# Optimization experiments

Measured on AMD Instinct MI355X. Metric: run time of the kernel, lower is better.

The kernel has to match this reference:

```python
import math
import jax, jax.numpy as jnp
from jax import lax
import numpy as np

D_MODEL = 2048
BATCH = 1
SEQ = 8192
DEPTH = 2
DEC_BATCH = 16
DEC_SEQ = 2048

PLE_DIM = 256
GRID_W = 64
QBLK = 128
N_BRANCH = 4
H_A = 4
DK_A = 64
DV_A = 128
H_B = 4
Q_RANK_B = 512
KV_RANK_B = 512
DN_B = 128
DR_B = 64
DV_B = 128
H_C = 4
KV_C = 2
DH_C = 128
H_D = 4
DH_D = 128
DILATIONS = ((128, 1), (512, 4), (2048, 16))
N_DIL = 3
BRANCH_W = 512
D_FF = 4 * D_MODEL
N_BUCKETS = 32
REL_MAX_DIST = 1024
N_BIAS_HEADS = H_A + N_DIL * H_D
ROPE_THETA = 10000.0
NORM_EPS = 1e-6
NEG_INF = -1e30
IN_SIZES = (H_A * 2 * DK_A, H_A * 2 * DK_A, H_A * DV_A,
            Q_RANK_B, KV_RANK_B, DR_B,
            H_C * DH_C, KV_C * DH_C, KV_C * DH_C,
            N_DIL * H_D * DH_D, H_D * DH_D, H_D * DH_D)
IN_SPLITS = tuple(int(s) for s in np.cumsum(IN_SIZES)[:-1])
IN_WIDTH = int(sum(IN_SIZES))


def rms_norm(x, g):
    xf = x.astype(jnp.float32)
    y = xf * lax.rsqrt(jnp.mean(xf * xf, axis=-1, keepdims=True) + NORM_EPS)
    return (y * g).astype(x.dtype)


def rel_bucket(rel):
    half = N_BUCKETS // 2
    exact = half // 2
    n = jnp.abs(rel)
    nf = jnp.maximum(n, 1).astype(jnp.float32)
    large = exact + (jnp.log(nf / exact) / math.log(REL_MAX_DIST / exact) * (half - exact)).astype(jnp.int32)
    large = jnp.minimum(large, half - 1)
    return jnp.where(rel > 0, half, 0) + jnp.where(n < exact, n, large)


def rope(x, pos):
    d = x.shape[-1]
    half = d // 2
    inv = jnp.power(ROPE_THETA, -2.0 * jnp.arange(half, dtype=jnp.float32) / d)
    ang = pos[:, None] * inv[None, :]
    cos = jnp.cos(ang)[:, None, :]
    sin = jnp.sin(ang)[:, None, :]
    x1 = x[..., :half].astype(jnp.float32)
    x2 = x[..., half:].astype(jnp.float32)
    return jnp.concatenate([x1 * cos - x2 * sin, x2 * cos + x1 * sin], axis=-1).astype(x.dtype)


def axial_rope(x, row, col):
    half = x.shape[-1] // 2
    return jnp.concatenate([rope(x[..., :half], row), rope(x[..., half:], col)], axis=-1)


def dense_attention(q, k, v, bias_tbl, scale):
    B, S, Hk, G, dk = q.shape
    T = k.shape[1]
    nb = S // QBLK
    qb = q.reshape(B, nb, QBLK, Hk, G, dk).transpose(1, 0, 2, 3, 4, 5)
    kpos = jnp.arange(T, dtype=jnp.int32)

    def one(args):
        qblk, idx = args
        s = jnp.einsum('bqhgd,bkhd->bhgqk', qblk, k, preferred_element_type=jnp.float32) * scale
        if bias_tbl is not None:
            qpos = idx * QBLK + jnp.arange(QBLK, dtype=jnp.int32)
            bucket = rel_bucket(kpos[None, :] - qpos[:, None])
            s = s + bias_tbl[bucket].transpose(2, 3, 0, 1)
        p = jax.nn.softmax(s, axis=-1)
        return jnp.einsum('bhgqk,bkhd->bqhgd', p.astype(v.dtype), v)

    o = lax.map(one, (qb, jnp.arange(nb, dtype=jnp.int32)))
    return o.transpose(1, 0, 2, 3, 4, 5).reshape(B, S, Hk, G, v.shape[-1])


def dilated_band_attention(q, k, v, window, dil, bias_tbl, scale):
    B, S, H, d = q.shape
    half = window // (2 * dil)
    L = S // dil
    nb = -(-L // half)
    Lp = nb * half

    def to_sub(x):
        return x.reshape(B, L, dil, H, x.shape[-1]).transpose(0, 2, 1, 3, 4)

    qs = jnp.pad(to_sub(q), ((0, 0), (0, 0), (0, Lp - L), (0, 0), (0, 0))).reshape(B, dil, nb, half, H, d)

    def key_blocks(x):
        xp = jnp.pad(to_sub(x), ((0, 0), (0, 0), (half, Lp - L + half), (0, 0), (0, 0)))
        xb = xp.reshape(B, dil, nb + 2, half, H, x.shape[-1])
        return jnp.concatenate([xb[:, :, :-2], xb[:, :, 1:-1], xb[:, :, 2:]], axis=3)

    kb = key_blocks(k)
    vb = key_blocks(v)
    s = jnp.einsum('brnqhd,brnkhd->brnhqk', qs, kb, preferred_element_type=jnp.float32) * scale
    qi = jnp.arange(half, dtype=jnp.int32)[:, None]
    kj = jnp.arange(3 * half, dtype=jnp.int32)[None, :]
    rel = kj - half - qi
    bias = bias_tbl[rel_bucket(rel * dil)].transpose(2, 0, 1)
    kpos = (jnp.arange(nb, dtype=jnp.int32)[:, None] - 1) * half + kj
    valid = (kpos >= 0) & (kpos < L)
    mask = (jnp.abs(rel) <= half)[None] & valid[:, None, :]
    s = jnp.where(mask[:, None], s + bias, NEG_INF)
    lse = jax.nn.logsumexp(s, axis=-1)
    p = jnp.exp(s - lse[..., None])
    o = jnp.einsum('brnhqk,brnkhd->brnqhd', p.astype(v.dtype), vb)
    o = o.reshape(B, dil, Lp, H, d)[:, :, :L].transpose(0, 2, 1, 3, 4).reshape(B, S, H, d)
    lse = lse.transpose(0, 1, 2, 4, 3).reshape(B, dil, Lp, H)[:, :, :L].transpose(0, 2, 1, 3).reshape(B, S, H)
    return o, lse


def diff_attention(aq, ak, av, q_g, k_g, lq1, lk1, lq2, lk2, out_g, bias_tbl, lam_init):
    B, S, _ = aq.shape
    q = rms_norm(aq.reshape(B, S, H_A, 2, DK_A), q_g)
    k = rms_norm(ak.reshape(B, S, H_A, 2, DK_A), k_g)
    v = av.reshape(B, S, H_A, DV_A)
    tbl = bias_tbl[:, :, None]
    o1 = dense_attention(q[:, :, :, 0, None], k[:, :, :, 0], v, tbl, DK_A ** -0.5)
    o2 = dense_attention(q[:, :, :, 1, None], k[:, :, :, 1], v, tbl, DK_A ** -0.5)
    lam = (jnp.exp(jnp.sum(lq1.astype(jnp.float32) * lk1.astype(jnp.float32)))
           - jnp.exp(jnp.sum(lq2.astype(jnp.float32) * lk2.astype(jnp.float32))) + lam_init)
    o = (o1 - lam.astype(o1.dtype) * o2)[:, :, :, 0]
    o = rms_norm(o, out_g) * (1.0 - lam_init)
    return o.reshape(B, S, H_A * DV_A)


def latent_attention(cq, ckv, kr, cq_g, ckv_g, w_uq, w_ukv, q_g, k_g, pos):
    B, S, _ = cq.shape
    q = (rms_norm(cq, cq_g) @ w_uq).reshape(B, S, H_B, DN_B + DR_B)
    kv = (rms_norm(ckv, ckv_g) @ w_ukv).reshape(B, S, H_B, DN_B + DV_B)
    k_nope = kv[..., :DN_B]
    v = kv[..., DN_B:]
    k = jnp.concatenate([k_nope, jnp.broadcast_to(kr[:, :, None, :], (B, S, H_B, DR_B))], axis=-1)
    q = rms_norm(q, q_g)
    k = rms_norm(k, k_g)
    q = jnp.concatenate([q[..., :DN_B], rope(q[..., DN_B:], pos)], axis=-1)
    k = jnp.concatenate([k[..., :DN_B], rope(k[..., DN_B:], pos)], axis=-1)
    o = dense_attention(q[:, :, :, None], k, v, None, (DN_B + DR_B) ** -0.5)
    return o.reshape(B, S, H_B * DV_B)


def axial_gqa(cq, ck, cv, q_g, k_g, row, col):
    B, S, _ = cq.shape
    q = axial_rope(rms_norm(cq.reshape(B, S, H_C, DH_C), q_g), row, col)
    k = axial_rope(rms_norm(ck.reshape(B, S, KV_C, DH_C), k_g), row, col)
    v = cv.reshape(B, S, KV_C, DH_C)
    o = dense_attention(q.reshape(B, S, KV_C, H_C // KV_C, DH_C), k, v, None, DH_C ** -0.5)
    return o.reshape(B, S, H_C * DH_C)


def dilated_mixture(dq, dk, dv, q_g, k_g, bias_tbl):
    B, S, _ = dq.shape
    q = rms_norm(dq.reshape(B, S, N_DIL, H_D, DH_D), q_g)
    k = rms_norm(dk.reshape(B, S, H_D, DH_D), k_g)
    v = dv.reshape(B, S, H_D, DH_D)
    outs = []
    lses = []
    for g, (window, dil) in enumerate(DILATIONS):
        o, l = dilated_band_attention(q[:, :, g], k, v, window, dil,
                                      bias_tbl[:, g * H_D:(g + 1) * H_D], DH_D ** -0.5)
        outs.append(o)
        lses.append(l)
    w = jax.nn.softmax(jnp.stack(lses), axis=0)
    o = jnp.einsum('gbsh,gbshd->bshd', w.astype(v.dtype), jnp.stack(outs))
    return o.reshape(B, S, H_D * DH_D)


def setup_inputs(seed: int = 0) -> dict:
    key = jax.random.key(seed)
    ks = iter(jax.random.split(key, 40))
    f32 = jnp.float32

    def nrm(shape, scale):
        return jax.random.normal(next(ks), shape, f32) * scale

    def gain(shape):
        return 1.0 + 0.1 * jax.random.normal(next(ks), shape, f32)

    return {
        'x_prompt': nrm((BATCH, SEQ, D_MODEL), 1.0),
        'x_sample': nrm((DEC_BATCH, DEC_SEQ, D_MODEL), 1.0),
        'p_prompt': nrm((DEPTH, BATCH, SEQ, PLE_DIM), 1.0),
        'p_sample': nrm((DEPTH, DEC_BATCH, DEC_SEQ, PLE_DIM), 1.0),
        'rel_bias': nrm((N_BUCKETS, N_BIAS_HEADS), 0.5),
        'norm_mix': gain((DEPTH, D_MODEL)),
        'w_in': nrm((DEPTH, D_MODEL, IN_WIDTH), D_MODEL ** -0.5),
        'a_q_norm': gain((DEPTH, DK_A)),
        'a_k_norm': gain((DEPTH, DK_A)),
        'a_lambda_q1': nrm((DEPTH, DK_A), 0.1),
        'a_lambda_k1': nrm((DEPTH, DK_A), 0.1),
        'a_lambda_q2': nrm((DEPTH, DK_A), 0.1),
        'a_lambda_k2': nrm((DEPTH, DK_A), 0.1),
        'a_out_norm': gain((DEPTH, DV_A)),
        'b_cq_norm': gain((DEPTH, Q_RANK_B)),
        'b_ckv_norm': gain((DEPTH, KV_RANK_B)),
        'b_w_uq': nrm((DEPTH, Q_RANK_B, H_B * (DN_B + DR_B)), Q_RANK_B ** -0.5),
        'b_w_ukv': nrm((DEPTH, KV_RANK_B, H_B * (DN_B + DV_B)), KV_RANK_B ** -0.5),
        'b_q_norm': gain((DEPTH, DN_B + DR_B)),
        'b_k_norm': gain((DEPTH, DN_B + DR_B)),
        'c_q_norm': gain((DEPTH, DH_C)),
        'c_k_norm': gain((DEPTH, DH_C)),
        'd_q_norm': gain((DEPTH, DH_D)),
        'd_k_norm': gain((DEPTH, DH_D)),
        'w_gate': nrm((DEPTH, N_BRANCH, D_MODEL, D_MODEL), D_MODEL ** -0.5),
        'w_branch': nrm((DEPTH, N_BRANCH, BRANCH_W, D_MODEL), BRANCH_W ** -0.5),
        'w_out': nrm((DEPTH, D_MODEL, D_MODEL), D_MODEL ** -0.5),
        'norm_ffn': gain((DEPTH, D_MODEL)),
        'w_ff1': nrm((DEPTH, D_MODEL, D_FF), D_MODEL ** -0.5),
        'w_ff2': nrm((DEPTH, D_FF, D_MODEL), D_FF ** -0.5),
        'norm_ple': gain((DEPTH, D_MODEL)),
        'w_ple_gate': nrm((DEPTH, D_MODEL, D_MODEL), D_MODEL ** -0.5),
        'w_ple_proj': nrm((DEPTH, PLE_DIM, D_MODEL), PLE_DIM ** -0.5),
    }


def reference(x_prompt, x_sample, p_prompt, p_sample, rel_bias, norm_mix, w_in,
# ... rest of the reference not shown
```

## Files before the change

kernel.hip:

```cpp
#include <hip/hip_runtime.h>
#include <hip/hip_cooperative_groups.h>
#include <cstdio>
#include <cstdint>
namespace cg = cooperative_groups;

#ifndef COOP
#define COOP 1
#endif
#ifndef ATTN_V2
#define ATTN_V2 1
#endif

#define LAS __attribute__((address_space(3)))
typedef unsigned short bf16_t;
typedef short bf16x8 __attribute__((ext_vector_type(8)));
typedef float f32x4 __attribute__((ext_vector_type(4)));
typedef float f32x16 __attribute__((ext_vector_type(16)));
typedef unsigned u32x4 __attribute__((ext_vector_type(4)));
typedef unsigned u32x2 __attribute__((ext_vector_type(2)));
typedef float f32x4u __attribute__((ext_vector_type(4), aligned(4)));

constexpr int DM = 2048, TALL = 40960, TP = 8192, SS = 2048;
constexpr int NP = 5120;
constexpr int TCM = 24576;
// ... 10 lines not shown
constexpr size_t WS_TABD = 384 * 1024;
constexpr size_t WS_W = 1 * MiB;
constexpr size_t WO_IN = 0;
constexpr size_t WO_INV = WO_IN + (size_t)NP * 2048 * 2;
constexpr size_t WO_G = WO_INV + (size_t)NVT * 2048 * 2;
constexpr size_t WO_B = WO_G + (size_t)8192 * 2048 * 2;
constexpr size_t WO_O = WO_B + (size_t)8192 * 512 * 2;
constexpr size_t WO_1 = WO_O + (size_t)2048 * 2048 * 2;
constexpr size_t WO_2 = WO_1 + (size_t)8192 * 2048 * 2;
constexpr size_t WO_PG = WO_2 + (size_t)2048 * 8192 * 2;
constexpr size_t WO_PP = WO_PG + (size_t)2048 * 2048 * 2;
constexpr size_t WO_UQ = WO_PP + (size_t)2048 * 256 * 2;
constexpr size_t WO_UKN = WO_UQ + (size_t)768 * 512 * 2;
constexpr size_t WO_UKV = WO_UKN + (size_t)512 * 512 * 2;
constexpr size_t WO_END = WO_UKV + (size_t)512 * 512 * 2;
static_assert(WO_END <= 148 * MiB, "weights");
constexpr size_t WS_H = WS_W + 148 * MiB;
constexpr size_t WS_R1 = WS_H + (size_t)TCM * 2048 * 2;
constexpr size_t R1_PROJ = 0;
constexpr size_t R1_VT = R1_PROJ + (size_t)TCM * NP * 2;
constexpr size_t R1_QB = R1_VT + (size_t)NVT * TCM * 2;
constexpr size_t R1_KB = R1_QB + (size_t)TCM * 768 * 2;
constexpr size_t R1_VTB = R1_KB + (size_t)TCM * 768 * 2;
constexpr size_t R1_END = R1_VTB + (size_t)512 * TCM * 2;
static_assert(R1_END >= (size_t)TCM * 8192 * 2, "Y / FFH overlay");
constexpr size_t WS_R2 = WS_R1 + R1_END;
constexpr size_t WS_R3 = WS_R2 + (size_t)TCM * 2048 * 4;
constexpr size_t WS_END = WS_R3 + (size_t)TCM * 2048 * 2;

constexpr int LDS_BYTES = 147456;

__device__ __forceinline__ unsigned cvt_pk_bf16(float lo, float hi) { unsigned r; asm volatile("v_cvt_pk_bf16_f32 %0, %1, %2" : "=v"(r) : "v"(lo), "v"(hi)); return r; }
__device__ __forceinline__ float bf_lo(unsigned u) { return __uint_as_float(u << 16); }
__device__ __forceinline__ float bf_hi(unsigned u) { return __uint_as_float(u & 0xffff0000u); }
__device__ __forceinline__ float wave_sum(float v) {
#pragma unroll
    for (int o = 1; o < 64; o <<= 1) v += __shfl_xor(v, o);
    return v;
}
__device__ __forceinline__ float sigmoidf_fast(float x) { return __builtin_amdgcn_rcpf(1.0f + __builtin_amdgcn_exp2f(-x * LOG2E)); }
__device__ __forceinline__ const float* xrow_ptr(const float* s0, const float* s1, int m) { return m < TP ? s0 + (size_t)m * DM : s1 + (size_t)(m - TP) * DM; }

namespace pg8 {
constexpr int BM = 256, BK = 64, HALF = 128, HTB = HALF * BK * 2, STAGE_BYTES = 8 * HTB, NXCD = 8, WGM = 8;
__host__ __device__ __forceinline__ int lds_byte(int r, int c) { const int st = (r >> 4) * 2 + (c >> 5), rr = r & 15, cc = c & 31, ob = rr * 64 + cc * 2; return st * 1024 + (ob ^ (((ob >> 9) & 1) << 5)); }
__host__ __device__ __forceinline__ void stage_rc(int b, int& R, int& C) { const int st = b / 1024, sb = b % 1024, swz = sb ^ (((sb >> 9) & 1) << 5); R = (st >> 1) * 16 + swz / 64; C = (st & 1) * 32 + (swz % 64) / 2; }
__host__ __device__ __forceinline__ int perm32(int rho) { const int n = rho >> 4, i = rho & 15; return 8 * (i >> 2) + 4 * n + (i & 3); }

struct Unit { int pm, pn; long aoff; };
struct Gemm { const bf16_t* A; const bf16_t* Bt; int lda, ldb, K; };

struct Order {
    int nM, nN, nwg, G, c, rep, adiv; long astep;
    __device__ void init(int nM_, int nN_, int G_, int c_, int rep_, int adiv_, long astep_) { nM = nM_; nN = nN_; nwg = nM * nN; G = G_; c = c_; rep = rep_; adiv = adiv_; astep = astep_; }
    __device__ bool next(int i, Unit& u) const {
        const int t = i / rep, sub = i - t * rep;
        const long L = (long)t * G + c; if (L >= nwg) return false;
        int wgid = (int)L; { const int q = nwg / NXCD, r = nwg % NXCD, xcd = wgid % NXCD, off = wgid / NXCD; wgid = (xcd < r ? xcd * (q + 1) : r * (q + 1) + (xcd - r) * q) + off; }
        const int nig = WGM * nN, gid = wgid / nig, fm = gid * WGM, gsz = (nM - fm) < WGM ? (nM - fm) : WGM;
        u.pm = fm + ((wgid % nig) % gsz); const int pn = (wgid % nig) / gsz; u.pn = pn + sub * nN; u.aoff = (long)(pn / adiv) * astep; return true;
    }
};

enum { EK_BF16 = 0, EK_SPLIT192 = 1, EK_RELU2 = 2, EK_GATE = 3, EK_RES = 4, EK_PLE = 5 };
struct Epi {
    static constexpr bool PERM = true;
    int kind; bf16_t* O; long ldc; const bf16_t* Y; float* part; const float* xs0; const float* xs1; float* xout; int m0;
    __device__ __forceinline__ void operator()(const f32x4 (&acc)[2][2][4][2], const Unit& u, int wr, int wc, int fr, int fq) const {
        const int row0 = u.pm * BM + wr * 64 + fr, col0 = u.pn * BM + wc * 32 + 8 * fq;
        if (kind <= EK_RELU2) {
#pragma unroll
            for (int ai = 0; ai < 2; ++ai)
#pragma unroll
                for (int m = 0; m < 4; ++m) { const int row = row0 + ai * HALF + m * 16;
#pragma unroll
                    for (int bj = 0; bj < 2; ++bj) { int col = col0 + bj * HALF; f32x4 v0 = acc[ai][bj][m][0], v1 = acc[ai][bj][m][1];
                        if (kind == EK_RELU2) {
#pragma unroll
                            for (int e = 0; e < 4; ++e) { float a = fmaxf(v0[e], 0.f), b = fmaxf(v1[e], 0.f); v0[e] = a * a; v1[e] = b * b; } }
                        if (kind == EK_SPLIT192) col = (col >> 7) * 192 + (col & 127);
                        u32x4 w; w.x = cvt_pk_bf16(v0[0], v0[1]); w.y = cvt_pk_bf16(v0[2], v0[3]); w.z = cvt_pk_bf16(v1[0], v1[1]); w.w = cvt_pk_bf16(v1[2], v1[3]);
                        *(u32x4*)(O + (size_t)row * ldc + col) = w; } }
        } else if (kind == EK_GATE) {
            const int b = col0 >> 11, cc = col0 & 2047;
#pragma unroll
            for (int ai = 0; ai < 2; ++ai)
#pragma unroll
                for (int m = 0; m < 4; ++m) { const int row = row0 + ai * HALF + m * 16;
#pragma unroll
                    for (int bj = 0; bj < 2; ++bj) { const int c = cc + bj * HALF; f32x4 v0 = acc[ai][bj][m][0], v1 = acc[ai][bj][m][1];
                        const u32x4 y = *(const u32x4*)(Y + (size_t)row * 8192 + (size_t)b * 2048 + c);
                        float* pp = part + (size_t)row * 2048 + c;
                        f32x4 p0 = (f32x4){0.f, 0.f, 0.f, 0.f}, p1 = p0;
                        if (b > 0) { p0 = *(const f32x4*)pp; p1 = *(const f32x4*)(pp + 4); }
                        p0[0] += sigmoidf_fast(v0[0]) * bf_lo(y.x); p0[1] += sigmoidf_fast(v0[1]) * bf_hi(y.x);
                        p0[2] += sigmoidf_fast(v0[2]) * bf_lo(y.y); p0[3] += sigmoidf_fast(v0[3]) * bf_hi(y.y);
                        p1[0] += sigmoidf_fast(v1[0]) * bf_lo(y.z); p1[1] += sigmoidf_fast(v1[1]) * bf_hi(y.z);
                        p1[2] += sigmoidf_fast(v1[2]) * bf_lo(y.w); p1[3] += sigmoidf_fast(v1[3]) * bf_hi(y.w);
                        if (b < 3) { *(f32x4*)pp = p0; *(f32x4*)(pp + 4) = p1; }
                        else { u32x4 w; w.x = cvt_pk_bf16(p0[0], p0[1]); w.y = cvt_pk_bf16(p0[2], p0[3]); w.z = cvt_pk_bf16(p1[0], p1[1]); w.w = cvt_pk_bf16(p1[2], p1[3]);
                            *(u32x4*)(O + (size_t)row * 2048 + c) = w; } } }
        } else {
#pragma unroll
            for (int ai = 0; ai < 2; ++ai)
#pragma unroll
                for (int m = 0; m < 4; ++m) { const int row = row0 + ai * HALF + m * 16; const int gm = m0 + row;
                    const float* xs = xrow_ptr(xs0, xs1, gm); float* xo = xout + (size_t)gm * DM;
#pragma unroll
                    for (int bj = 0; bj < 2; ++bj) { const int col = col0 + bj * HALF; f32x4 v0 = acc[ai][bj][m][0], v1 = acc[ai][bj][m][1];
                        const f32x4 x0 = *(const f32x4*)(xs + col), x1 = *(const f32x4*)(xs + col + 4);
                        if (kind == EK_PLE) { const u32x4 y = *(const u32x4*)(Y + (size_t)row * 2048 + col);
                            v0[0] = sigmoidf_fast(v0[0]) * bf_lo(y.x); v0[1] = sigmoidf_fast(v0[1]) * bf_hi(y.x); v0[2] = sigmoidf_fast(v0[2]) * bf_lo(y.y); v0[3] = sigmoidf_fast(v0[3]) * bf_hi(y.y);
                            v1[0] = sigmoidf_fast(v1[0]) * bf_lo(y.z); v1[1] = sigmoidf_fast(v1[1]) * bf_hi(y.z); v1[2] = sigmoidf_fast(v1[2]) * bf_lo(y.w); v1[3] = sigmoidf_fast(v1[3]) * bf_hi(y.w); }
                        *(f32x4*)(xo + col) = x0 + v0; *(f32x4*)(xo + col + 4) = x1 + v1; } }
        }
    }
};

template <bool ALIGN_EPI = true>
__device__ __forceinline__ void gemm_phase(LAS unsigned char* lds, const Gemm g, const Order& S, const Epi& E, const int tid) {
    const int wid = __builtin_amdgcn_readfirstlane(tid >> 6), lane = tid & 63, wr = wid >> 2, wc = wid & 3, fr = lane & 15, fq = lane >> 4;
    const int K = g.K, nt = K / BK;
    unsigned voffA[2], voffB[2];
#pragma unroll
    for (int i = 0; i < 2; ++i) { int R, C; stage_rc(tid * 16 + i * 8192, R, C); const int Rb = Epi::PERM ? ((R & ~31) + perm32(R & 31)) : R;
        voffA[i] = (unsigned)(R * g.lda + C) * 2u; voffB[i] = (unsigned)(Rb * g.ldb + C) * 2u; }
    const size_t kstep = (size_t)(BK * 2);
    const size_t hstA = (size_t)HALF * g.lda * 2, hstB = (size_t)HALF * g.ldb * 2;
    const size_t tstA = 2 * hstA, tstB = 2 * hstB;
    const unsigned ldsw = (unsigned)wid * 1024u;
    const int aoff = lds_byte(wr * 64 + fr, fq * 8), boff = lds_byte(wc * 32 + fr, fq * 8);
#define PG8_SA(b, h) (((b) * 2 + (h)) * HTB)
#define PG8_SB(b, h) ((4 + (b) * 2 + (h)) * HTB)
#define PG8_STAGE(bufoff, gbase, voff) do { _Pragma("unroll") for (int _i = 0; _i < 2; ++_i) \
        __builtin_amdgcn_global_load_lds((const unsigned*)((const char*)(gbase) + (voff)[_i]), (LAS unsigned*)(lds + (bufoff) + ldsw + _i * 8192), 16, 0, 0); } while (0)
#define PG8_LDA(dst, b, h) do { _Pragma("unroll") for (int m = 0; m < 4; ++m) _Pragma("unroll") for (int k = 0; k < 2; ++k) dst[m][k] = *(const LAS bf16x8*)(lds + PG8_SA(b, h) + aoff + m * 2048 + k * 1024); } while (0)
#define PG8_LDB(dst, b, h) do { _Pragma("unroll") for (int n = 0; n < 2; ++n) _Pragma("unroll") for (int k = 0; k < 2; ++k) dst[n][k] = *(const LAS bf16x8*)(lds + PG8_SB(b, h) + boff + n * 2048 + k * 1024); } while (0)
#define PG8_MMA(ai, bj, At, Bt) do { __builtin_amdgcn_s_setprio(1); _Pragma("unroll") for (int m = 0; m < 4; ++m) _Pragma("unroll") for (int n = 0; n < 2; ++n) _Pragma("unroll") for (int k = 0; k < 2; ++k) \
        acc[ai][bj][m][n] = __builtin_amdgcn_mfma_f32_16x16x32_bf16(Bt[n][k], At[m][k], acc[ai][bj][m][n], 0, 0, 0); __builtin_amdgcn_s_setprio(0); } while (0)
#define PG8_WAIT_V(n) asm volatile("s_waitcnt vmcnt(" #n ")" ::: "memory")
#define PG8_WAIT_L(n) asm volatile("s_waitcnt lgkmcnt(" #n ")" ::: "memory")
#define PG8_BAR __builtin_amdgcn_s_barrier()
#define PG8_SCHED __builtin_amdgcn_sched_barrier(0)
    Unit cur, nxt; int ui = 0;
    if (!S.next(0, cur)) return;
    f32x4 acc[2][2][4][2];
#pragma unroll
    for (int a = 0; a < 2; ++a)
#pragma unroll
        for (int b = 0; b < 2; ++b)
#pragma unroll
            for (int m = 0; m < 4; ++m)
#pragma unroll
                for (int n = 0; n < 2; ++n) acc[a][b][m][n] = (f32x4){0.f, 0.f, 0.f, 0.f};
    bf16x8 At[4][2], B0[2][2], B1[2][2];
    const char* cA = (const char*)g.A + (size_t)cur.pm * tstA + cur.aoff; const char* cB = (const char*)g.Bt + (size_t)cur.pn * tstB;
    PG8_STAGE(PG8_SB(0, 0), cB, voffB); PG8_STAGE(PG8_SB(0, 1), cB + hstB, voffB); PG8_STAGE(PG8_SA(0, 0), cA, voffA); PG8_STAGE(PG8_SA(0, 1), cA + hstA, voffA);
    if (wr == 1) PG8_BAR;
    PG8_WAIT_V(2); PG8_BAR;
    PG8_STAGE(PG8_SB(1, 0), cB + kstep, voffB); PG8_STAGE(PG8_SA(1, 0), cA + kstep, voffA); PG8_STAGE(PG8_SB(1, 1), cB + hstB + kstep, voffB);
    PG8_WAIT_V(6); PG8_BAR;
    for (;;) {
        const bool has_next = S.next(ui + 1, nxt);
        const char* nA = has_next ? (const char*)g.A + (size_t)nxt.pm * tstA + nxt.aoff : cA; const char* nB = has_next ? (const char*)g.Bt + (size_t)nxt.pn * tstB : cB;
        for (int t = 0; t < nt; t += 2) {
            const bool last = (t == nt - 2);
            const char* a1 = cA + (size_t)(t + 1) * kstep;
            const char* a2 = last ? nA : cA + (size_t)(t + 2) * kstep; const char* b2 = last ? nB : cB + (size_t)(t + 2) * kstep;
            const char* a3 = a2 + kstep; const char* b3 = b2 + kstep;
            PG8_LDB(B0, 0, 0); PG8_LDB(B1, 0, 1); PG8_SCHED; PG8_LDA(At, 0, 0); PG8_STAGE(PG8_SA(1, 1), a1 + hstA, voffA);
            PG8_WAIT_V(8); PG8_WAIT_L(0); PG8_BAR; PG8_MMA(0, 0, At, B0); PG8_MMA(0, 1, At, B1); PG8_BAR; PG8_SCHED;
            PG8_LDA(At, 0, 1); PG8_STAGE(PG8_SB(0, 0), b2, voffB); PG8_STAGE(PG8_SB(0, 1), b2 + hstB, voffB); PG8_STAGE(PG8_SA(0, 0), a2, voffA);
            PG8_WAIT_V(8); PG8_WAIT_L(0); PG8_BAR; PG8_MMA(1, 0, At, B0); PG8_MMA(1, 1, At, B1); PG8_BAR; PG8_SCHED;
            PG8_LDB(B0, 1, 0); PG8_LDB(B1, 1, 1); PG8_SCHED; PG8_LDA(At, 1, 0); PG8_STAGE(PG8_SA(0, 1), a2 + hstA, voffA);
            PG8_WAIT_V(8); PG8_WAIT_L(0); PG8_BAR; PG8_MMA(0, 0, At, B0); PG8_MMA(0, 1, At, B1); PG8_BAR; PG8_SCHED;
            PG8_LDA(At, 1, 1); PG8_STAGE(PG8_SB(1, 0), b3, voffB); PG8_STAGE(PG8_SB(1, 1), b3 + hstB, voffB); PG8_STAGE(PG8_SA(1, 0), a3, voffA);
            PG8_WAIT_V(8); PG8_WAIT_L(0); PG8_BAR; PG8_MMA(1, 0, At, B0); PG8_MMA(1, 1, At, B1); PG8_BAR; PG8_SCHED;
        }
        if constexpr (ALIGN_EPI) { if (wr == 0) PG8_BAR; }
        E(acc, cur, wr, wc, fr, fq);
        if (!has_next) break;
#pragma unroll
        for (int a = 0; a < 2; ++a)
#pragma unroll
            for (int b = 0; b < 2; ++b)
#pragma unroll
                for (int m = 0; m < 4; ++m)
#pragma unroll
                    for (int n = 0; n < 2; ++n) acc[a][b][m][n] = (f32x4){0.f, 0.f, 0.f, 0.f};
        cur = nxt; cA = nA; cB = nB; ++ui;
        if constexpr (ALIGN_EPI) { if (wr == 1) PG8_BAR; }
    }
    PG8_WAIT_V(0);
    if constexpr (!ALIGN_EPI) { if (wr == 0) PG8_BAR; }
    PG8_BAR;
#undef PG8_SA
#undef PG8_SB
#undef PG8_STAGE
#undef PG8_LDA
#undef PG8_LDB
#undef PG8_MMA
#undef PG8_WAIT_V
#undef PG8_WAIT_L
#undef PG8_BAR
#undef PG8_SCHED
}
}

struct Args { const float* in[33]; float* out; unsigned char* ws; int ph_lo, ph_hi; };
enum { I_XP = 0, I_XS, I_PP, I_PS, I_RELB, I_NMIX, I_WIN, I_AQN, I_AKN, I_ALQ1, I_ALK1, I_ALQ2, I_ALK2, I_AON, I_BCQN, I_BCKVN, I_BWUQ, I_BWUKV, I_BQN, I_BKN,
       I_CQN, I_CKN, I_DQN, I_DKN, I_WG, I_WB, I_WO, I_NFFN, I_W1, I_W2, I_NPLE, I_WPG, I_WPP };

__device__ __forceinline__ int rel_bucket(int rel) {
    const int n = rel < 0 ? -rel : rel;
    const float nf = (float)(n > 1 ? n : 1);
    int large = 8 + (int)(logf(nf / 8.0f) / 4.852030263919617f * 8.0f);
    large = large < 15 ? large : 15;
    return (rel > 0 ? 16 : 0) + (n < 8 ? n : large);
}
__device__ __forceinline__ void build_tables(const float* relb, float* tabA, float* tabD, int gtid, int gthreads) {
    for (int i = gtid; i < 4 * TABA_N; i += gthreads) { const int h = i / TABA_N, d = i % TABA_N - TABA_OFF; tabA[i] = relb[rel_bucket(d) * 16 + h] * LOG2E; }
    for (int i = gtid; i < 12 * TABD_N; i += gthreads) { const int gh = i / TABD_N, d = i % TABD_N - TABD_OFF; const int g = gh >> 2; const int dil = g == 0 ? 1 : (g == 1 ? 4 : 16);
        const int ad = d < 0 ? -d : d; const bool ok = (ad % dil == 0) && (ad <= 64 * dil);
        tabD[i] = ok ? relb[rel_bucket(d) * 16 + 4 + gh] * LOG2E : -1e30f; }
}
__device__ __forceinline__ void transpose_item(const float* W, int N, int k0, int n0, bf16_t* dst, int K, LAS float* scr, int lane) {
#pragma unroll 8
    for (int i = 0; i < 32; ++i) { const int kk = 2 * i + (lane >> 5); scr[kk * 33 + (lane & 31)] = W[(size_t)(k0 + kk) * N + n0 + (lane & 31)]; }
    asm volatile("s_waitcnt lgkmcnt(0)" ::: "memory");
    const int c = lane & 7;
#pragma unroll
    for (int j = 0; j < 4; ++j) { const int n = (lane >> 3) + 8 * j; const LAS float* s = scr + (8 * c) * 33 + n;
        u32x4 o; o.x = cvt_pk_bf16(s[0 * 33], s[1 * 33]); o.y = cvt_pk_bf16(s[2 * 33], s[3 * 33]); o.z = cvt_pk_bf16(s[4 * 33], s[5 * 33]); o.w = cvt_pk_bf16(s[6 * 33], s[7 * 33]);
        *(u32x4*)(dst + (size_t)n * K + k0 + 8 * c) = o; }
    asm volatile("s_waitcnt lgkmcnt(0)" ::: "memory");
}
__device__ __forceinline__ int win_row(int n0) {
    if (n0 < 512) return PC_AQ + n0;
    if (n0 < 1024) return PC_AK + (n0 - 512);
    if (n0 < 1536) return -(0 + (n0 - 1024) + 1);
    if (n0 < 2048) return PC_BCQ + (n0 - 1536);
    if (n0 < 2560) return PC_BCKV + (n0 - 2048);
    if (n0 < 2624) return PC_BKR + (n0 - 2560);
    if (n0 < 3136) return PC_CQ + (n0 - 2624);
    if (n0 < 3392) return PC_CK + (n0 - 3136);
    if (n0 < 3648) return -(512 + (n0 - 3392) + 1);
    if (n0 < 5184) return PC_DQ + (n0 - 3648);
    if (n0 < 5696) return PC_DK + (n0 - 5184);
    return -(768 + (n0 - 5696) + 1);
}
__device__ __forceinline__ void convert_weights(const Args& a, int layer, unsigned char* W, LAS float* scr, int gw, int ngw, int lane) {
    constexpr int I_IN = 32 * 194, I_G = 4 * 32 * 64, I_B = 4 * 8 * 64, I_O = 32 * 64, I_1 = 32 * 256, I_2 = 128 * 64, I_PG = 32 * 64, I_PPn = 4 * 64, I_UQ = 8 * 24, I_UKV = 8 * 32;
    constexpr int NIT = I_IN + I_G + I_B + I_O + I_1 + I_2 + I_PG + I_PPn + I_UQ + I_UKV;
    for (int it = gw; it < NIT; it += ngw) {
        int r = it;
        if (r < I_IN) { const int kb = r / 194, nb = r % 194; const int dr = win_row(nb * 32);
            bf16_t* dst = dr >= 0 ? (bf16_t*)(W + WO_IN) + (size_t)dr * 2048 : (bf16_t*)(W + WO_INV) + (size_t)(-dr - 1) * 2048;
            transpose_item(a.in[I_WIN] + (size_t)layer * 2048 * 6208, 6208, kb * 64, nb * 32, dst, 2048, scr, lane); continue; } r -= I_IN;
        if (r < I_G) { const int b = r / 2048, q = r % 2048, kb = q / 64, nb = q % 64;
            transpose_item(a.in[I_WG] + ((size_t)layer * 4 + b) * 2048 * 2048, 2048, kb * 64, nb * 32, (bf16_t*)(W + WO_G) + ((size_t)b * 2048 + nb * 32) * 2048, 2048, scr, lane); continue; } r -= I_G;
        if (r < I_B) { const int b = r / 512, q = r % 512, kb = q / 64, nb = q % 64;
            transpose_item(a.in[I_WB] + ((size_t)layer * 4 + b) * 512 * 2048, 2048, kb * 64, nb * 32, (bf16_t*)(W + WO_B) + ((size_t)b * 2048 + nb * 32) * 512, 512, scr, lane); continue; } r -= I_B;
        if (r < I_O) { const int kb = r / 64, nb = r % 64;
            transpose_item(a.in[I_WO] + (size_t)layer * 2048 * 2048, 2048, kb * 64, nb * 32, (bf16_t*)(W + WO_O) + (size_t)(nb * 32) * 2048, 2048, scr, lane); continue; } r -= I_O;
        if (r < I_1) { const int kb = r / 256, nb = r % 256;
            transpose_item(a.in[I_W1] + (size_t)layer * 2048 * 8192, 8192, kb * 64, nb * 32, (bf16_t*)(W + WO_1) + (size_t)(nb * 32) * 2048, 2048, scr, lane); continue; } r -= I_1;
        if (r < I_2) { const int kb = r / 64, nb = r % 64;
            transpose_item(a.in[I_W2] + (size_t)layer * 8192 * 2048, 2048, kb * 64, nb * 32, (bf16_t*)(W + WO_2) + (size_t)(nb * 32) * 8192, 8192, scr, lane); continue; } r -= I_2;
        if (r < I_PG) { const int kb = r / 64, nb = r % 64;
            transpose_item(a.in[I_WPG] + (size_t)layer * 2048 * 2048, 2048, kb * 64, nb * 32, (bf16_t*)(W + WO_PG) + (size_t)(nb * 32) * 2048, 2048, scr, lane); continue; } r -= I_PG;
        if (r < I_PPn) { const int kb = r / 64, nb = r % 64;
            transpose_item(a.in[I_WPP] + (size_t)layer * 256 * 2048, 2048, kb * 64, nb * 32, (bf16_t*)(W + WO_PP) + (size_t)(nb * 32) * 256, 256, scr, lane); continue; } r -= I_PPn;
        if (r < I_UQ) { const int kb = r / 24, nb = r % 24;
            transpose_item(a.in[I_BWUQ] + (size_t)layer * 512 * 768, 768, kb * 64, nb * 32, (bf16_t*)(W + WO_UQ) + (size_t)(nb * 32) * 512, 512, scr, lane); continue; } r -= I_UQ;
        { const int kb = r / 32, nb = r % 32; const int n0 = nb * 32, h = n0 >> 8, j0 = n0 & 255;
            bf16_t* dst = j0 < 128 ? (bf16_t*)(W + WO_UKN) + (size_t)(h * 128 + j0) * 512 : (bf16_t*)(W + WO_UKV) + (size_t)(h * 128 + j0 - 128) * 512;
            transpose_item(a.in[I_BWUKV] + (size_t)layer * 512 * 1024, 1024, kb * 64, n0, dst, 512, scr, lane); }
    }
}

__device__ __forceinline__ void norm_row(const float* x, const float* g, bf16_t* out, int lane) {
    f32x4 v[8]; float s = 0.f;
#pragma unroll
    for (int j = 0; j < 8; ++j) { v[j] = *(const f32x4*)(x + 4 * lane + 256 * j); s += (v[j][0] * v[j][0] + v[j][1] * v[j][1]) + (v[j][2] * v[j][2] + v[j][3] * v[j][3]); }
    const float rs = 1.0f / sqrtf(wave_sum(s) * (1.0f / 2048.0f) + EPS);
#pragma unroll
    for (int j = 0; j < 8; ++j) { const f32x4 gg = *(const f32x4*)(g + 4 * lane + 256 * j);
        u32x2 w; w.x = cvt_pk_bf16(v[j][0] * rs * gg[0], v[j][1] * rs * gg[1]); w.y = cvt_pk_bf16(v[j][2] * rs * gg[2], v[j][3] * rs * gg[3]);
        *(u32x2*)(out + 4 * lane + 256 * j) = w; }
}
__device__ __forceinline__ void load8(const bf16_t* p, float (&f)[8]) { const u32x4 v = *(const u32x4*)p; f[0] = bf_lo(v.x); f[1] = bf_hi(v.x); f[2] = bf_lo(v.y); f[3] = bf_hi(v.y); f[4] = bf_lo(v.z); f[5] = bf_hi(v.z); f[6] = bf_lo(v.w); f[7] = bf_hi(v.w); }
__device__ __forceinline__ void store8(bf16_t* p, const float (&f)[8]) { u32x4 w; w.x = cvt_pk_bf16(f[0], f[1]); w.y = cvt_pk_bf16(f[2], f[3]); w.z = cvt_pk_bf16(f[4], f[5]); w.w = cvt_pk_bf16(f[6], f[7]); *(u32x4*)p = w; }
template <int GRP> __device__ __forceinline__ void norm8(float (&f)[8], const float* g, float scale, int lane) {
    float s = 0.f;
#pragma unroll
    for (int e = 0; e < 8; ++e) s += f[e] * f[e];
#pragma unroll
    for (int o = 1; o < GRP; o <<= 1) s += __shfl_xor(s, o);
    const float rs = scale / sqrtf(s * (1.0f / (GRP * 8)) + EPS);
    const int gi = (lane & (GRP - 1)) * 8;
#pragma unroll
    for (int e = 0; e < 8; ++e) f[e] = f[e] * rs * g[gi + e];
}
__device__ __forceinline__ float rope_inv(int i) { return __builtin_amdgcn_exp2f(-(float)i * (13.287712379549449f / 32.0f)) * 0.15915494309189535f; }
__device__ __forceinline__ void sincos_rev(float rev, float& sn, float& cs) { rev -= rintf(rev); sn = __builtin_amdgcn_sinf(rev); cs = __builtin_amdgcn_cosf(rev); }
__device__ __forceinline__ void axial_rope8(float (&f)[8], float rowpos, float colpos, int lane) {
    const int j = lane & 15, hf = j >> 3, jj = j & 7; const float pos = hf ? colpos : rowpos; const float sgn = jj < 4 ? -1.f : 1.f; const int i0 = 8 * (jj & 3);
#pragma unroll
    for (int e = 0; e < 8; ++e) { const float pv = __shfl_xor(f[e], 4); float sn, cs; sincos_rev(pos * rope_inv(i0 + e), sn, cs); f[e] = f[e] * cs + sgn * pv * sn; }
}
__device__ __forceinline__ void post1_row(const Args& a, int layer, bf16_t* P, int tseq, int lane) {
    float f[8];
    const float sA = 0.125f * LOG2E, sC = 0.08838834764831845f * LOG2E;
    load8(P + PC_AQ + 8 * lane, f); norm8<8>(f, a.in[I_AQN] + layer * 64, sA, lane); store8(P + PC_AQ + 8 * lane, f);
    load8(P + PC_AK + 8 * lane, f); norm8<8>(f, a.in[I_AKN] + layer * 64, 1.f, lane); store8(P + PC_AK + 8 * lane, f);
    load8(P + PC_BCQ + 8 * lane, f); norm8<64>(f, a.in[I_BCQN] + layer * 512, 1.f, lane); store8(P + PC_BCQ + 8 * lane, f);
    load8(P + PC_BCKV + 8 * lane, f); norm8<64>(f, a.in[I_BCKVN] + layer * 512, 1.f, lane); store8(P + PC_BCKV + 8 * lane, f);
    const float rowpos = (float)(tseq >> 6), colpos = (float)(tseq & 63);
    load8(P + PC_CQ + 8 * lane, f); norm8<16>(f, a.in[I_CQN] + layer * 128, sC, lane); axial_rope8(f, rowpos, colpos, lane); store8(P + PC_CQ + 8 * lane, f);
    { const int l2 = lane & 31; load8(P + PC_CK + 8 * l2, f); norm8<16>(f, a.in[I_CKN] + layer * 128, 1.f, lane); axial_rope8(f, rowpos, colpos, lane); if (lane < 32) store8(P + PC_CK + 8 * l2, f); }
#pragma unroll
    for (int p = 0; p < 3; ++p) { load8(P + PC_DQ + 512 * p + 8 * lane, f); norm8<16>(f, a.in[I_DQN] + layer * 128, sC, lane); store8(P + PC_DQ + 512 * p + 8 * lane, f); }
    load8(P + PC_DK + 8 * lane, f); norm8<16>(f, a.in[I_DKN] + layer * 128, 1.f, lane); store8(P + PC_DK + 8 * lane, f);
}
__device__ __forceinline__ void mla_norm_rope(float (&f)[8], float (&r)[4], const float* g, float scale, float pos, int lane) {
    const int j = lane & 15;
    float s = 0.f;
#pragma unroll
    for (int e = 0; e < 8; ++e) s += f[e] * f[e];
#pragma unroll
    for (int e = 0; e < 4; ++e) s += r[e] * r[e];
#pragma unroll
    for (int o = 1; o < 16; o <<= 1) s += __shfl_xor(s, o);
    const float rs = scale / sqrtf(s * (1.0f / 192.0f) + EPS);
#pragma unroll
    for (int e = 0; e < 8; ++e) f[e] = f[e] * rs * g[8 * j + e];
#pragma unroll
    for (int e = 0; e < 4; ++e) r[e] = r[e] * rs * g[128 + 4 * j + e];
    const float sgn = j < 8 ? -1.f : 1.f; const int i0 = 4 * (j & 7);
#pragma unroll
    for (int e = 0; e < 4; ++e) { const float pv = __shfl_xor(r[e], 8); float sn, cs; sincos_rev(pos * rope_inv(i0 + e), sn, cs); r[e] = r[e] * cs + sgn * pv * sn; }
}
__device__ __forceinline__ void post2_row(const Args& a, int layer, bf16_t* Q, bf16_t* Kr, const bf16_t* P, int tseq, int lane) {
// ... 334 lines not shown
                q0 = q - row0; }
            else { u -= c3; S = SS;
                if (u < c4) { mixer = 1; q0 = (u % 8) * 256; head = (u / 8) % 4; row0 = npr * TP + (u / 32) * SS; }
                else if (u < c4 + c5) { u -= c4; mixer = 2; q0 = (u % 8) * 256; head = (u / 8) % 4; row0 = npr * TP + (u / 32) * SS; }
                else { u -= c4 + c5; mixer = 0; q0 = (u % 16) * 128; head = (u / 16) % 4; row0 = npr * TP + (u / 64) * SS; } } }
        attn2_unit(a, B, layer, mixer, head, row0, S, q0, tid, lane, wave, lds);
    }
}

__global__ void __launch_bounds__(512, 2) mega(Args a) {
    extern __shared__ __attribute__((aligned(16))) unsigned char lds_raw[];
    LAS unsigned char* lds = (LAS unsigned char*)lds_raw;
    const int G = gridDim.x, bx = blockIdx.x;
    unsigned char* ws = a.ws;
    unsigned* ctl = (unsigned*)(ws + WS_CTL);
    float* tabA = (float*)(ws + WS_TABA); float* tabD = (float*)(ws + WS_TABD);
    unsigned char* W = ws + WS_W;
    bf16_t* H = (bf16_t*)(ws + WS_H);
    bf16_t* PROJ = (bf16_t*)(ws + WS_R1 + R1_PROJ); bf16_t* VT = (bf16_t*)(ws + WS_R1 + R1_VT); bf16_t* QB = (bf16_t*)(ws + WS_R1 + R1_QB);
    bf16_t* KB = (bf16_t*)(ws + WS_R1 + R1_KB); bf16_t* VTB = (bf16_t*)(ws + WS_R1 + R1_VTB);
    bf16_t* Y = (bf16_t*)(ws + WS_R1); bf16_t* FFH = (bf16_t*)(ws + WS_R1);
    bf16_t* BR = (bf16_t*)(ws + WS_R2); float* PART = (float*)(ws + WS_R2); bf16_t* U = (bf16_t*)(ws + WS_R2);
    bf16_t* MERGED = (bf16_t*)(ws + WS_R3); bf16_t* P16 = (bf16_t*)(ws + WS_R3);
    cg::grid_group grid = cg::this_grid();

    for (int pid = a.ph_lo; pid < a.ph_hi; ++pid) {
        int tid = threadIdx.x; asm volatile("" : "+v"(tid));
        const int lane = tid & 63, wave = __builtin_amdgcn_readfirstlane(tid >> 6);
        const int gw = bx * 8 + wave, ngw = G * 8;
        const int layer = pid / 31, q = pid % 31;
        if (q == 0) {
            if (layer == 0) build_tables(a.in[I_RELB], tabA, tabD, bx * 512 + tid, G * 512);
#ifndef NO_CONV
            convert_weights(a, layer, W, (LAS float*)(lds + wave * 16384), gw, ngw, lane);
#endif
        } else {
            const int chunk = (q - 1) / 15, k = (q - 1) % 15 + 1;
            const int m0 = chunk == 0 ? 0 : 16384, TC = chunk == 0 ? 16384 : 24576, nMt = TC / 256;
            const float* xs0 = layer == 0 ? a.in[I_XP] : a.out; const float* xs1 = layer == 0 ? a.in[I_XS] : a.out + (size_t)TP * DM;
#ifdef NO_ROWS
            if (0) {
#else
            if (k == 1 || k == 10 || k == 13) {
#endif
                if (k == 1 || k == 10) { if (k == 10) { xs0 = a.out; xs1 = a.out + (size_t)TP * DM; }
                    const float* g = (k == 1 ? a.in[I_NMIX] : a.in[I_NFFN]) + layer * DM;
                    for (int r = gw; r < TC; r += ngw) norm_row(xrow_ptr(xs0, xs1, m0 + r), g, H + (size_t)r * DM, lane);
                } else {
                    const float* g = a.in[I_NPLE] + layer * DM;
                    for (int r = gw; r < TC; r += ngw) { const int m = m0 + r; norm_row(a.out + (size_t)m * DM, g, H + (size_t)r * DM, lane);
                        const float* pr = m < TP ? a.in[I_PP] + ((size_t)layer * TP + m) * 256 : a.in[I_PS] + ((size_t)layer * 32768 + (m - TP)) * 256;
                        const f32x4 v = *(const f32x4*)(pr + 4 * lane); u32x2 w; w.x = cvt_pk_bf16(v[0], v[1]); w.y = cvt_pk_bf16(v[2], v[3]); *(u32x2*)(P16 + (size_t)r * 256 + 4 * lane) = w; }
                }
#ifdef NO_ROWS
            } else if (0) {
#else
            } else if (k == 3 || k == 5) {
#endif
                for (int r = gw; r < TC; r += ngw) { const int m = m0 + r; const int tseq = m < TP ? m : (m - TP) % SS;
                    if (k == 3) post1_row(a, layer, PROJ + (size_t)r * NP, tseq, lane);
                    else post2_row(a, layer, QB + (size_t)r * 768, KB + (size_t)r * 768, PROJ + (size_t)r * NP, tseq, lane); }
            } else if (k == 6) {
                AttnBufs B{PROJ, VT, QB, KB, VTB, BR, tabA, tabD};
#ifndef NO_ATTN
                #if ATTN_V2
                attn2_phase(a, B, layer, chunk, ctl + 64 * (layer * 2 + chunk), tid, lane, wave, lds);
#else
                attn_phase(a, B, layer, chunk, ctl + 64 * (layer * 2 + chunk), lane, (LAS float*)(lds + wave * 16384));
#endif
#endif
            } else {
                const int njobs = (k == 2) ? 2 : (k == 4 ? 3 : 1);
                int coff = 0;
                for (int j = 0; j < njobs; ++j) {
                    pg8::Gemm g; pg8::Epi E; int nM = nMt, nN = 8, rep = 1, adiv = 1 << 30; long astep = 0;
                    E.kind = pg8::EK_BF16; E.O = nullptr; E.ldc = 0; E.Y = nullptr; E.part = nullptr; E.xs0 = xs0; E.xs1 = xs1; E.xout = a.out; E.m0 = m0;
                    g.A = H; g.Bt = (const bf16_t*)(W + WO_IN); g.lda = 2048; g.ldb = 2048; g.K = 2048;
                    if (k == 2 && j == 0) { nN = NP / 256; E.O = PROJ; E.ldc = NP; }
                    else if (k == 2) { g.A = (const bf16_t*)(W + WO_INV); g.Bt = H; nM = NVT / 256; nN = nMt; E.O = VT; E.ldc = TCM; }
                    else if (k == 4 && j == 0) { g.A = PROJ + PC_BCQ; g.lda = NP; g.Bt = (const bf16_t*)(W + WO_UQ); g.ldb = 512; g.K = 512; nN = 3; E.O = QB; E.ldc = 768; }
                    else if (k == 4 && j == 1) { g.A = PROJ + PC_BCKV; g.lda = NP; g.Bt = (const bf16_t*)(W + WO_UKN); g.ldb = 512; g.K = 512; nN = 2; E.kind = pg8::EK_SPLIT192; E.O = KB; E.ldc = 768; }
                    else if (k == 4) { g.A = (const bf16_t*)(W + WO_UKV); g.lda = 512; g.Bt = PROJ + PC_BCKV; g.ldb = NP; g.K = 512; nM = 2; nN = nMt; E.O = VTB; E.ldc = TCM; }
                    else if (k == 7) { g.A = BR; g.Bt = (const bf16_t*)(W + WO_B); g.ldb = 512; g.K = 512; nN = 32; adiv = 8; astep = 1024; E.O = Y; E.ldc = 8192; }
                    else if (k == 8) { g.Bt = (const bf16_t*)(W + WO_G); rep = 4; E.kind = pg8::EK_GATE; E.O = MERGED; E.Y = Y; E.part = PART; }
                    else if (k == 9) { g.A = MERGED; g.Bt = (const bf16_t*)(W + WO_O); E.kind = pg8::EK_RES; }
                    else if (k == 11) { g.Bt = (const bf16_t*)(W + WO_1); nN = 32; E.kind = pg8::EK_RELU2; E.O = FFH; E.ldc = 8192; }
                    else if (k == 12) { g.A = FFH; g.lda = 8192; g.Bt = (const bf16_t*)(W + WO_2); g.ldb = 8192; g.K = 8192; E.kind = pg8::EK_RES; E.xs0 = a.out; E.xs1 = a.out + (size_t)TP * DM; }
                    else if (k == 14) { g.A = P16; g.lda = 256; g.Bt = (const bf16_t*)(W + WO_PP); g.ldb = 256; g.K = 256; E.O = U; E.ldc = 2048; }
                    else { g.Bt = (const bf16_t*)(W + WO_PG); E.kind = pg8::EK_PLE; E.Y = U; E.xs0 = a.out; E.xs1 = a.out + (size_t)TP * DM; }
                    pg8::Order S; S.init(nM, nN, G, (bx + G - coff) % G, rep, adiv, astep);
#ifndef NO_GEMM
                    pg8::gemm_phase<true>(lds, g, S, E, tid);
#endif
                    coff = (coff + (nM * nN) % G) % G;
                }
            }
        }
        if (pid + 1 < a.ph_hi) grid.sync();
    }
}

extern "C" void kernel_launch(void* const* d_in, const int* in_sizes, int n_in, void* d_out, int out_size, void* d_ws, size_t ws_size, hipStream_t stream) {
    static int grid = 0;
    if (grid == 0) {
        if (n_in != 33 || out_size != TALL * DM || ws_size < WS_END) { fprintf(stderr, "kernel_launch: unexpected shapes (n_in %d out %d ws %zu need %zu)\n", n_in, out_size, ws_size, (size_t)WS_END); grid = -1; return; }
        int dev = 0, cus = 0, per_cu = 0;
        hipGetDevice(&dev); hipDeviceGetAttribute(&cus, hipDeviceAttributeMultiprocessorCount, dev);
        if (hipFuncSetAttribute((const void*)mega, hipFuncAttributeMaxDynamicSharedMemorySize, LDS_BYTES) != hipSuccess) { fprintf(stderr, "kernel_launch: hipFuncSetAttribute failed\n"); grid = -1; return; }
        if (hipOccupancyMaxActiveBlocksPerMultiprocessor(&per_cu, (const void*)mega, 512, LDS_BYTES) != hipSuccess || per_cu < 1) per_cu = 1;
        (void)hipGetLastError();
        grid = cus * per_cu;
        if (grid <= 0) grid = 256;
    }
    if (grid < 0) return;
    hipMemsetAsync((char*)d_ws + WS_CTL, 0, 4096, stream);
    Args a{};
    for (int i = 0; i < 33; ++i) a.in[i] = (const float*)d_in[i];
    a.out = (float*)d_out; a.ws = (unsigned char*)d_ws;
    constexpr int NPH = 62;
#if COOP
    a.ph_lo = 0; a.ph_hi = NPH;
    void* args[] = {&a};
    hipError_t e = hipLaunchCooperativeKernel((const void*)mega, dim3(grid), dim3(512), args, LDS_BYTES, stream);
    if (e != hipSuccess) fprintf(stderr, "cooperative launch failed: %s (grid %d)\n", hipGetErrorString(e), grid);
#else
    for (int p = 0; p < NPH; ++p) { a.ph_lo = p; a.ph_hi = p + 1; hipLaunchKernelGGL(mega, dim3(grid), dim3(512), LDS_BYTES, stream, a); }
#endif
}
```

Baseline: 18.19 ms.

## Interleave gate weight columns so each tile reduces all four branches in-register

Gate weights are now stored with a permuted column layout, so one 256-wide output tile holds the gate logits of all four branches for the same 64 output channels. The gate epilogue sums sigmoid(gate)*branch across the four branches in registers and writes the merged bf16 output directly. This drops the fp32 partial-sum buffer and its read-modify-write traffic across four sequential passes (rep=4), and the ordering dependence between those passes. The cost is a more complex weight-transpose index mapping and narrower 8-byte loads and stores in the epilogue.

```diff
diff --git a/kernel.hip b/kernel.hip
--- a/kernel.hip
+++ b/kernel.hip
@@ -116,24 +116,18 @@
                         u32x4 w; w.x = cvt_pk_bf16(v0[0], v0[1]); w.y = cvt_pk_bf16(v0[2], v0[3]); w.z = cvt_pk_bf16(v1[0], v1[1]); w.w = cvt_pk_bf16(v1[2], v1[3]);
                         *(u32x4*)(O + (size_t)row * ldc + col) = w; } }
         } else if (kind == EK_GATE) {
-            const int b = col0 >> 11, cc = col0 & 2047;
+            const int oc = u.pn * 64 + wc * 16 + 4 * fq;
 #pragma unroll
             for (int ai = 0; ai < 2; ++ai)
 #pragma unroll
                 for (int m = 0; m < 4; ++m) { const int row = row0 + ai * HALF + m * 16;
-#pragma unroll
-                    for (int bj = 0; bj < 2; ++bj) { const int c = cc + bj * HALF; f32x4 v0 = acc[ai][bj][m][0], v1 = acc[ai][bj][m][1];
-                        const u32x4 y = *(const u32x4*)(Y + (size_t)row * 8192 + (size_t)b * 2048 + c);
-                        float* pp = part + (size_t)row * 2048 + c;
-                        f32x4 p0 = (f32x4){0.f, 0.f, 0.f, 0.f}, p1 = p0;
-                        if (b > 0) { p0 = *(const f32x4*)pp; p1 = *(const f32x4*)(pp + 4); }
-                        p0[0] += sigmoidf_fast(v0[0]) * bf_lo(y.x); p0[1] += sigmoidf_fast(v0[1]) * bf_hi(y.x);
-                        p0[2] += sigmoidf_fast(v0[2]) * bf_lo(y.y); p0[3] += sigmoidf_fast(v0[3]) * bf_hi(y.y);
-                        p1[0] += sigmoidf_fast(v1[0]) * bf_lo(y.z); p1[1] += sigmoidf_fast(v1[1]) * bf_hi(y.z);
-                        p1[2] += sigmoidf_fast(v1[2]) * bf_lo(y.w); p1[3] += sigmoidf_fast(v1[3]) * bf_hi(y.w);
-                        if (b < 3) { *(f32x4*)pp = p0; *(f32x4*)(pp + 4) = p1; }
-                        else { u32x4 w; w.x = cvt_pk_bf16(p0[0], p0[1]); w.y = cvt_pk_bf16(p0[2], p0[3]); w.z = cvt_pk_bf16(p1[0], p1[1]); w.w = cvt_pk_bf16(p1[2], p1[3]);
-                            *(u32x4*)(O + (size_t)row * 2048 + c) = w; } } }
+                    const bf16_t* yp = Y + (size_t)row * 8192 + oc;
+                    f32x4 r = (f32x4){0.f, 0.f, 0.f, 0.f};
+#pragma unroll
+                    for (int b = 0; b < 4; ++b) { const u32x2 y = *(const u32x2*)(yp + b * 2048); const f32x4 v = acc[ai][b >> 1][m][b & 1];
+                        r[0] += sigmoidf_fast(v[0]) * bf_lo(y.x); r[1] += sigmoidf_fast(v[1]) * bf_hi(y.x); r[2] += sigmoidf_fast(v[2]) * bf_lo(y.y); r[3] += sigmoidf_fast(v[3]) * bf_hi(y.y); }
+                    u32x2 w; w.x = cvt_pk_bf16(r[0], r[1]); w.y = cvt_pk_bf16(r[2], r[3]);
+                    *(u32x2*)(O + (size_t)row * 2048 + oc) = w; }
         } else {
 #pragma unroll
             for (int ai = 0; ai < 2; ++ai)
@@ -258,7 +252,7 @@
         const int ad = d < 0 ? -d : d; const bool ok = (ad % dil == 0) && (ad <= 64 * dil);
         tabD[i] = ok ? relb[rel_bucket(d) * 16 + 4 + gh] * LOG2E : -1e30f; }
 }
-__device__ __forceinline__ void transpose_item(const float* W, int N, int k0, int n0, bf16_t* dst, int K, LAS float* scr, int lane) {
+__device__ __forceinline__ void transpose_item(const float* W, int N, int k0, int n0, bf16_t* dst, int K, LAS float* scr, int lane, int gate_b = -1) {
 #pragma unroll 8
     for (int i = 0; i < 32; ++i) { const int kk = 2 * i + (lane >> 5); scr[kk * 33 + (lane & 31)] = W[(size_t)(k0 + kk) * N + n0 + (lane & 31)]; }
     asm volatile("s_waitcnt lgkmcnt(0)" ::: "memory");
@@ -266,7 +260,9 @@
 #pragma unroll
     for (int j = 0; j < 4; ++j) { const int n = (lane >> 3) + 8 * j; const LAS float* s = scr + (8 * c) * 33 + n;
         u32x4 o; o.x = cvt_pk_bf16(s[0 * 33], s[1 * 33]); o.y = cvt_pk_bf16(s[2 * 33], s[3 * 33]); o.z = cvt_pk_bf16(s[4 * 33], s[5 * 33]); o.w = cvt_pk_bf16(s[6 * 33], s[7 * 33]);
-        *(u32x4*)(dst + (size_t)n * K + k0 + 8 * c) = o; }
+        size_t drow = (size_t)n;
+        if (gate_b >= 0) { const int nn = n0 + n, j = nn & 63; drow = (size_t)((nn >> 6) * 256 + 128 * (gate_b >> 1) + 32 * (j >> 4) + 8 * ((j >> 2) & 3) + 4 * (gate_b & 1) + (j & 3)); }
+        *(u32x4*)(dst + drow * K + k0 + 8 * c) = o; }
     asm volatile("s_waitcnt lgkmcnt(0)" ::: "memory");
 }
 __device__ __forceinline__ int win_row(int n0) {
@@ -292,7 +288,7 @@
             bf16_t* dst = dr >= 0 ? (bf16_t*)(W + WO_IN) + (size_t)dr * 2048 : (bf16_t*)(W + WO_INV) + (size_t)(-dr - 1) * 2048;
             transpose_item(a.in[I_WIN] + (size_t)layer * 2048 * 6208, 6208, kb * 64, nb * 32, dst, 2048, scr, lane); continue; } r -= I_IN;
         if (r < I_G) { const int b = r / 2048, q = r % 2048, kb = q / 64, nb = q % 64;
-            transpose_item(a.in[I_WG] + ((size_t)layer * 4 + b) * 2048 * 2048, 2048, kb * 64, nb * 32, (bf16_t*)(W + WO_G) + ((size_t)b * 2048 + nb * 32) * 2048, 2048, scr, lane); continue; } r -= I_G;
+            transpose_item(a.in[I_WG] + ((size_t)layer * 4 + b) * 2048 * 2048, 2048, kb * 64, nb * 32, (bf16_t*)(W + WO_G), 2048, scr, lane, b); continue; } r -= I_G;
         if (r < I_B) { const int b = r / 512, q = r % 512, kb = q / 64, nb = q % 64;
             transpose_item(a.in[I_WB] + ((size_t)layer * 4 + b) * 512 * 2048, 2048, kb * 64, nb * 32, (bf16_t*)(W + WO_B) + ((size_t)b * 2048 + nb * 32) * 512, 512, scr, lane); continue; } r -= I_B;
         if (r < I_O) { const int kb = r / 64, nb = r % 64;
@@ -793,7 +789,7 @@
                     else if (k == 4 && j == 1) { g.A = PROJ + PC_BCKV; g.lda = NP; g.Bt = (const bf16_t*)(W + WO_UKN); g.ldb = 512; g.K = 512; nN = 2; E.kind = pg8::EK_SPLIT192; E.O = KB; E.ldc = 768; }
                     else if (k == 4) { g.A = (const bf16_t*)(W + WO_UKV); g.lda = 512; g.Bt = PROJ + PC_BCKV; g.ldb = NP; g.K = 512; nM = 2; nN = nMt; E.O = VTB; E.ldc = TCM; }
                     else if (k == 7) { g.A = BR; g.Bt = (const bf16_t*)(W + WO_B); g.ldb = 512; g.K = 512; nN = 32; adiv = 8; astep = 1024; E.O = Y; E.ldc = 8192; }
-                    else if (k == 8) { g.Bt = (const bf16_t*)(W + WO_G); rep = 4; E.kind = pg8::EK_GATE; E.O = MERGED; E.Y = Y; E.part = PART; }
+                    else if (k == 8) { g.Bt = (const bf16_t*)(W + WO_G); nN = 32; E.kind = pg8::EK_GATE; E.O = MERGED; E.Y = Y; }
                     else if (k == 9) { g.A = MERGED; g.Bt = (const bf16_t*)(W + WO_O); E.kind = pg8::EK_RES; }
                     else if (k == 11) { g.Bt = (const bf16_t*)(W + WO_1); nN = 32; E.kind = pg8::EK_RELU2; E.O = FFH; E.ldc = 8192; }
                     else if (k == 12) { g.A = FFH; g.lda = 8192; g.Bt = (const bf16_t*)(W + WO_2); g.ldb = 8192; g.K = 8192; E.kind = pg8::EK_RES; E.xs0 = a.out; E.xs1 = a.out + (size_t)TP * DM; }
```

Measured after the change: 17.69 ms. 1.03x faster.
